# Performance work log

Measured on AMD Instinct MI355X. Metric: run time of the kernel, lower is better.

Reference implementation:

```python
import jax, jax.numpy as jnp
from jax import lax

D_MODEL = 1024
BATCH = 8
SEQ = 4096
DEPTH = 4
DEC_BATCH = 32
DEC_SEQ = 16
PAST_LEN = 2048

CHUNK = 64
Q_BLOCK = 128
N_MEM = 256
EPS = 1e-6
FOX_HEADS = 16
FOX_HEAD_DIM = D_MODEL // FOX_HEADS
FOX_WIDTH = FOX_HEADS * FOX_HEAD_DIM
FOX_IN = 3 * FOX_WIDTH + FOX_HEADS + FOX_WIDTH
FOX_SCALE = FOX_HEAD_DIM ** -0.5
MLA_HEADS = 16
MLA_NOPE = 64
MLA_ROPE = 32
MLA_V = 64
MLA_Q_LORA = 384
MLA_KV_LORA = 256
MLA_DOWN = MLA_Q_LORA + MLA_KV_LORA + MLA_ROPE
MLA_SCALE = (MLA_NOPE + MLA_ROPE) ** -0.5
ROPE_THETA = 10000.0
X_HEADS = 4
X_HEAD_DIM = D_MODEL // X_HEADS
X_WIDTH = X_HEADS * X_HEAD_DIM
X_SCALE = X_HEAD_DIM ** -0.5
D_FF = ((8 * D_MODEL + 3 * 256 - 1) // (3 * 256)) * 256
N_FOX = (DEPTH + 1) // 2
N_MLA = DEPTH // 2


def rms_normalize(x):
    x32 = x.astype(jnp.float32)
    return (x32 * lax.rsqrt(jnp.mean(x32 * x32, axis=-1, keepdims=True) + EPS)).astype(x.dtype)


def rmsnorm(x, g):
    return rms_normalize(x) * g


def rope(x, pos):
    half = x.shape[-1] // 2
    inv = ROPE_THETA ** (-jnp.arange(half, dtype=jnp.float32) / half)
    ang = pos.astype(jnp.float32)[:, None] * inv[None, :]
    if x.ndim == 4:
        ang = ang[:, None, :]
    cos, sin = jnp.cos(ang), jnp.sin(ang)
    x1 = x[..., :half].astype(jnp.float32)
    x2 = x[..., half:].astype(jnp.float32)
    return jnp.concatenate([x1 * cos - x2 * sin, x1 * sin + x2 * cos], axis=-1).astype(x.dtype)


def masked_softmax(scores, mask):
    return jax.nn.softmax(jnp.where(mask, scores, -jnp.inf), axis=-1)


def sweep_query_blocks(block_fn, q_arrays, q_pos):
    t = q_pos.shape[0]
    if t <= Q_BLOCK:
        return block_fn(*q_arrays, q_pos)
    nb = t // Q_BLOCK
    blocks = tuple(jnp.moveaxis(a.reshape((a.shape[0], nb, Q_BLOCK) + a.shape[2:]), 1, 0) for a in q_arrays)
    out = lax.map(lambda args: block_fn(*args), blocks + (q_pos.reshape(nb, Q_BLOCK),))
    out = jnp.moveaxis(out, 0, 1)
    return out.reshape((out.shape[0], t) + out.shape[3:])


def fox_mixer(h, q_pos, past, w_in, b_f, w_out):
    b, t, _ = h.shape
    proj = h @ w_in
    q, k, v, f_pre, gate = jnp.split(proj, [FOX_WIDTH, 2 * FOX_WIDTH, 3 * FOX_WIDTH, 3 * FOX_WIDTH + FOX_HEADS], axis=-1)
    q = q.reshape(b, t, FOX_HEADS, FOX_HEAD_DIM)
    k = k.reshape(b, t, FOX_HEADS, FOX_HEAD_DIM)
    v = v.reshape(b, t, FOX_HEADS, FOX_HEAD_DIM)
    logf = jax.nn.log_sigmoid((f_pre + b_f).astype(jnp.float32))
    if past is None:
        k_all, v_all, lf_all, k_pos = k, v, logf, q_pos
    else:
        k_all = jnp.concatenate([past[0], k], axis=1)
        v_all = jnp.concatenate([past[1], v], axis=1)
        lf_all = jnp.concatenate([past[2].astype(jnp.float32), logf], axis=1)
        k_pos = jnp.arange(k_all.shape[1], dtype=jnp.int32)
    cum = jnp.cumsum(lf_all, axis=1)
    ck = jnp.moveaxis(cum, 1, 2)[:, :, None, :]
    cq_all = cum[:, -t:]

    def block(qb, cqb, pq):
        s = jnp.einsum('bqhd,bkhd->bhqk', qb, k_all).astype(jnp.float32) * FOX_SCALE
        s = s + jnp.moveaxis(cqb, 1, 2)[..., None] - ck
        mask = k_pos[None, :] <= pq[:, None]
        p = masked_softmax(s, mask).astype(v_all.dtype)
        return jnp.einsum('bhqk,bkhd->bqhd', p, v_all)

    o = sweep_query_blocks(block, (q, cq_all), q_pos)
    o = o.reshape(b, t, FOX_WIDTH) * jax.nn.sigmoid(gate)
    return o @ w_out, (k, v, logf.astype(h.dtype))


def mla_mixer(h, q_pos, past, w_a, g_q, g_kv, w_qb, w_kvb, w_out):
    b, t, _ = h.shape
    a = h @ w_a
    c_q, c_kv, k_r = jnp.split(a, [MLA_Q_LORA, MLA_Q_LORA + MLA_KV_LORA], axis=-1)
    q = (rmsnorm(c_q, g_q) @ w_qb).reshape(b, t, MLA_HEADS, MLA_NOPE + MLA_ROPE)
    q_nope, q_rope = jnp.split(q, [MLA_NOPE], axis=-1)
    q_rope = rope(q_rope, q_pos)
    c_kv = rmsnorm(c_kv, g_kv)
    k_r = rope(k_r, q_pos)
    if past is None:
        ckv_all, kr_all, k_pos = c_kv, k_r, q_pos
    else:
        ckv_all = jnp.concatenate([past[0], c_kv], axis=1)
        kr_all = jnp.concatenate([past[1], k_r], axis=1)
        k_pos = jnp.arange(ckv_all.shape[1], dtype=jnp.int32)
    kv = (ckv_all @ w_kvb).reshape(b, ckv_all.shape[1], MLA_HEADS, MLA_NOPE + MLA_V)
    k_nope, v = jnp.split(kv, [MLA_NOPE], axis=-1)
    k_chunk = k_pos // CHUNK

    def block(qn, qr, pq):
        s = (jnp.einsum('bqhn,bkhn->bhqk', qn, k_nope)
             + jnp.einsum('bqhr,bkr->bhqk', qr, kr_all)).astype(jnp.float32) * MLA_SCALE
        mask = k_chunk[None, :] <= (pq // CHUNK)[:, None]
        p = masked_softmax(s, mask).astype(v.dtype)
        return jnp.einsum('bhqk,bkhd->bqhd', p, v)

    o = sweep_query_blocks(block, (q_nope, q_rope), q_pos)
    return o.reshape(b, t, MLA_HEADS * MLA_V) @ w_out, (c_kv, k_r)


def memory_kv(mem, g_mem, w_x_kv):
    m_l = rms_normalize(mem)[None] * g_mem[:, None, None, :]
    kv = jnp.einsum('lbnd,lde->lbne', m_l, w_x_kv)
    k, v = jnp.split(kv, 2, axis=-1)
    shp = (DEPTH, mem.shape[0], mem.shape[1], X_HEADS, X_HEAD_DIM)
    return k.reshape(shp), v.reshape(shp)


def cross_attn(h, mk, mv, w_q, w_o):
    b, t, _ = h.shape
    q = (h @ w_q).reshape(b, t, X_HEADS, X_HEAD_DIM)
    s = jnp.einsum('bqhd,bkhd->bhqk', q, mk).astype(jnp.float32) * X_SCALE
    p = jax.nn.softmax(s, axis=-1).astype(mv.dtype)
    o = jnp.einsum('bhqk,bkhd->bqhd', p, mv).reshape(b, t, X_WIDTH)
    return o @ w_o


def swiglu(h, w_gu, w_down):
    g, u = jnp.split(h @ w_gu, 2, axis=-1)
    return (jax.nn.silu(g) * u) @ w_down


def trunk(x, q_pos, fox_past, mla_past, mem_k, mem_v,
          g_mix, g_cross, g_ffn, g_final,
          w_fox_in, b_fox_f, w_fox_out,
          w_mla_a, g_mla_q, g_mla_kv, w_mla_qb, w_mla_kvb, w_mla_out,
          w_x_q, w_x_o, w_ffn_gu, w_ffn_down):
    fox_k, fox_v, fox_lf, mla_c, mla_r = [], [], [], [], []
    for i in range(DEPTH):
        j = i // 2
        h = rmsnorm(x, g_mix[i])
        if i % 2 == 0:
            past = None if fox_past is None else (fox_past[0][j], fox_past[1][j], fox_past[2][j])
            o, st = fox_mixer(h, q_pos, past, w_fox_in[j], b_fox_f[j], w_fox_out[j])
            fox_k.append(st[0]); fox_v.append(st[1]); fox_lf.append(st[2])
        else:
            past = None if mla_past is None else (mla_past[0][j], mla_past[1][j])
            o, st = mla_mixer(h, q_pos, past, w_mla_a[j], g_mla_q[j], g_mla_kv[j],
                              w_mla_qb[j], w_mla_kvb[j], w_mla_out[j])
            mla_c.append(st[0]); mla_r.append(st[1])
        x = x + o
        x = x + cross_attn(rmsnorm(x, g_cross[i]), mem_k[i], mem_v[i], w_x_q[i], w_x_o[i])
        x = x + swiglu(rmsnorm(x, g_ffn[i]), w_ffn_gu[i], w_ffn_down[i])
    y = rmsnorm(x, g_final)
    return y, jnp.stack(fox_k), jnp.stack(fox_v), jnp.stack(fox_lf), jnp.stack(mla_c), jnp.stack(mla_r)


def setup_inputs(seed: int = 0) -> dict:
    key = jax.random.key(seed)
    ks = iter(jax.random.split(key, 40))
    f32 = jnp.float32

    def nrm(shape, scale=1.0):
        return jax.random.normal(next(ks), shape, f32) * scale

    def gain(shape):
        return 1.0 + 0.05 * nrm(shape)

    d = D_MODEL
    return {
        "x_prompt": nrm((BATCH, SEQ, d)),
        "x_sample": nrm((DEC_BATCH, DEC_SEQ, d)),
        "mem_prompt": nrm((BATCH, N_MEM, d)),
        "cache_fox_k": nrm((N_FOX, DEC_BATCH, PAST_LEN, FOX_HEADS, FOX_HEAD_DIM)),
        "cache_fox_v": nrm((N_FOX, DEC_BATCH, PAST_LEN, FOX_HEADS, FOX_HEAD_DIM)),
        "cache_fox_logf": jax.nn.log_sigmoid(3.0 + 0.5 * nrm((N_FOX, DEC_BATCH, PAST_LEN, FOX_HEADS))),
        "cache_mla_ckv": nrm((N_MLA, DEC_BATCH, PAST_LEN, MLA_KV_LORA)),
        "cache_mla_krope": nrm((N_MLA, DEC_BATCH, PAST_LEN, MLA_ROPE)),
        "cache_mem_k": nrm((DEPTH, DEC_BATCH, N_MEM, X_HEADS, X_HEAD_DIM)),
        "cache_mem_v": nrm((DEPTH, DEC_BATCH, N_MEM, X_HEADS, X_HEAD_DIM)),
        "g_mix": gain((DEPTH, d)),
        "g_cross": gain((DEPTH, d)),
        "g_mem": gain((DEPTH, d)),
        "g_ffn": gain((DEPTH, d)),
        "g_final": gain((d,)),
        "w_fox_in": nrm((N_FOX, d, FOX_IN), d ** -0.5),
        "b_fox_f": 3.0 + 0.5 * nrm((N_FOX, FOX_HEADS)),
        "w_fox_out": nrm((N_FOX, FOX_WIDTH, d), FOX_WIDTH ** -0.5),
        "w_mla_a": nrm((N_MLA, d, MLA_DOWN), d ** -0.5),
        "g_mla_q": gain((N_MLA, MLA_Q_LORA)),
        "g_mla_kv": gain((N_MLA, MLA_KV_LORA)),
        "w_mla_qb": nrm((N_MLA, MLA_Q_LORA, MLA_HEADS * (MLA_NOPE + MLA_ROPE)), MLA_Q_LORA ** -0.5),
        "w_mla_kvb": nrm((N_MLA, MLA_KV_LORA, MLA_HEADS * (MLA_NOPE + MLA_V)), MLA_KV_LORA ** -0.5),
        "w_mla_out": nrm((N_MLA, MLA_HEADS * MLA_V, d), (MLA_HEADS * MLA_V) ** -0.5),
        "w_x_q": nrm((DEPTH, d, X_WIDTH), d ** -0.5),
        "w_x_kv": nrm((DEPTH, d, 2 * X_WIDTH), d ** -0.5),
        "w_x_o": nrm((DEPTH, X_WIDTH, d), X_WIDTH ** -0.5),
        "w_ffn_gu": nrm((DEPTH, d, 2 * D_FF), d ** -0.5),
        "w_ffn_down": nrm((DEPTH, D_FF, d), D_FF ** -0.5),
    }


def reference(x_prompt, x_sample, mem_prompt, cache_fox_k, cache_fox_v, cache_fox_logf,
              cache_mla_ckv, cache_mla_krope, cache_mem_k, cache_mem_v,
              g_mix, g_cross, g_mem, g_ffn, g_final,
              w_fox_in, b_fox_f, w_fox_out,
              w_mla_a, g_mla_q, g_mla_kv, w_mla_qb, w_mla_kvb, w_mla_out,
              w_x_q, w_x_kv, w_x_o, w_ffn_gu, w_ffn_down):
    mem_k_p, mem_v_p = memory_kv(mem_prompt, g_mem, w_x_kv)
    pos_p = jnp.arange(x_prompt.shape[1], dtype=jnp.int32)
    y_prompt, fk_p, fv_p, fl_p, mc_p, mr_p = trunk(
        x_prompt, pos_p, None, None, mem_k_p, mem_v_p,
        g_mix, g_cross, g_ffn, g_final, w_fox_in, b_fox_f, w_fox_out,
        w_mla_a, g_mla_q, g_mla_kv, w_mla_qb, w_mla_kvb, w_mla_out,
        w_x_q, w_x_o, w_ffn_gu, w_ffn_down)
    past_len = cache_fox_k.shape[2]
    pos_s = past_len + jnp.arange(x_sample.shape[1], dtype=jnp.int32)
    y_sample, fk_s, fv_s, fl_s, mc_s, mr_s = trunk(
        x_sample, pos_s, (cache_fox_k, cache_fox_v, cache_fox_logf), (cache_mla_ckv, cache_mla_krope),
        cache_mem_k, cache_mem_v,
        g_mix, g_cross, g_ffn, g_final, w_fox_in, b_fox_f, w_fox_out,
        w_mla_a, g_mla_q, g_mla_kv, w_mla_qb, w_mla_kvb, w_mla_out,
        w_x_q, w_x_o, w_ffn_gu, w_ffn_down)
    return (y_prompt, y_sample,
            fk_p, fv_p, fl_p, mc_p, mr_p, mem_k_p, mem_v_p,
            fk_s, fv_s, fl_s, mc_s, mr_s)
```

## Files before the change

### kernel.hip

```cpp
#include <hip/hip_runtime.h>
#include <cstdint>
#include <cstdio>
#include <cmath>

constexpr int D = 1024, MP = 32768, MS = 512, MT = MP + MS, SEQ = 4096, NBP = 8, NBS = 32, DSEQ = 16, PAST = 2048, NMEM = 256;
constexpr int DFF = 2816, KPAD = 2112;
constexpr float EPS = 1e-6f, LOG2E = 1.4426950408889634f;
constexpr float C2_FOX = 0.125f * LOG2E, C2_MLA = 0.10206207261596575f * LOG2E, C2_X = 0.0625f * LOG2E;

constexpr size_t O_Y = 0;
constexpr size_t O_FKP = (size_t)MT * D;
constexpr size_t O_FVP = O_FKP + (size_t)2 * MP * 1024;
constexpr size_t O_FLP = O_FVP + (size_t)2 * MP * 1024;
constexpr size_t O_MCP = O_FLP + (size_t)2 * MP * 16;
constexpr size_t O_MRP = O_MCP + (size_t)2 * MP * 256;
constexpr size_t O_MKP = O_MRP + (size_t)2 * MP * 32;
constexpr size_t O_MVP = O_MKP + (size_t)4 * 2048 * 1024;
constexpr size_t O_FKS = O_MVP + (size_t)4 * 2048 * 1024;
constexpr size_t O_FVS = O_FKS + (size_t)2 * MS * 1024;
constexpr size_t O_FLS = O_FVS + (size_t)2 * MS * 1024;
constexpr size_t O_MCS = O_FLS + (size_t)2 * MS * 16;
constexpr size_t O_MRS = O_MCS + (size_t)2 * MS * 256;
constexpr size_t O_END = O_MRS + (size_t)2 * MS * 32;

// ... 593 lines not shown
    } else {
#pragma unroll
        for (int b2 = 0; b2 < 2; ++b2) { p[b2][0] = f32x16{}; p[b2][1] = f32x16{}; }
    }
    bf16x8 qx[2][2];
    if (MODE) {
#pragma unroll
        for (int b2 = 0; b2 < 2; ++b2) { qx[b2][0] = *(const LAS bf16x8*)(qrl + (b2 * 2) * 1024); qx[b2][1] = *(const LAS bf16x8*)(qrl + (b2 * 2 + 1) * 1024); } }
#pragma unroll
    for (int d0 = 0; d0 < ND0; ++d0) { const bf16x8 k0 = *(const LAS bf16x8*)(kp + d0 * 2048), k1 = *(const LAS bf16x8*)(kp + d0 * 2048 + 512);
#pragma unroll
        for (int b2 = 0; b2 < 2; ++b2) { const bf16x8 qv = (d0 < 4) ? qr[b2][d0 & 3] : qx[b2][d0 & 1];
            p[b2][0] = __builtin_amdgcn_mfma_f32_32x32x16_bf16(k0, qv, p[b2][0], 0, 0, 0); p[b2][1] = __builtin_amdgcn_mfma_f32_32x32x16_bf16(k1, qv, p[b2][1], 0, 0, 0); } }
    if (MODE == 0 && DIAG) {
#pragma unroll
        for (int b2 = 0; b2 < 2; ++b2) { const int qrel = 32 * b2 + r32;
#pragma unroll
            for (int r = 0; r < 16; ++r) { const int kv = 4 * hi + (r & 3) + 8 * (r >> 2); if (kv > qrel) p[b2][0][r] = -INFINITY; if (kv + 32 > qrel) p[b2][1][r] = -INFINITY; } } }
    asm volatile("s_nop 15\n\ts_nop 7" : "+v"(p[0][0]), "+v"(p[0][1]), "+v"(p[1][0]), "+v"(p[1][1]));
#if FA_PROBE_VALU
    { float dd[8];
#pragma unroll
      for (int i = 0; i < 8; ++i) dd[i] = m[0] + (float)i;
#pragma unroll
      for (int k = 0; k < FA_PROBE_VALU; ++k)
#pragma unroll
        for (int i = 0; i < 8; ++i) dd[i] = ex2(dd[i]);
#pragma unroll
      for (int i = 0; i < 8; ++i) asm volatile("" :: "v"(dd[i])); }
#endif
#pragma unroll
    for (int b2 = 0; b2 < 2; ++b2) {
        const float rm = rowmax_a(p[b2][0], p[b2][1]);
        const float mn = max2f(m[b2], rm), alpha = ex2(m[b2] - mn); m[b2] = mn;
        typedef float f32x2s __attribute__((ext_vector_type(2))); f32x2s sa2 = {0.f, 0.f};
#pragma unroll
        for (int r = 0; r < 16; ++r) { p[b2][0][r] = ex2(p[b2][0][r] - mn); p[b2][1][r] = ex2(p[b2][1][r] - mn); sa2 += (f32x2s){p[b2][0][r], p[b2][1][r]}; }
        l[b2] = l[b2] * alpha + (sa2[0] + sa2[1]);
#pragma unroll
        for (int r = 0; r < 16; ++r) { o[b2][0][r] *= alpha; o[b2][1][r] *= alpha; }
        pw[b2][0] = (u32x4){pk2(p[b2][0][0], p[b2][0][1]), pk2(p[b2][0][2], p[b2][0][3]), pk2(p[b2][0][4], p[b2][0][5]), pk2(p[b2][0][6], p[b2][0][7])};
        pw[b2][1] = (u32x4){pk2(p[b2][0][8], p[b2][0][9]), pk2(p[b2][0][10], p[b2][0][11]), pk2(p[b2][0][12], p[b2][0][13]), pk2(p[b2][0][14], p[b2][0][15])};
        pw[b2][2] = (u32x4){pk2(p[b2][1][0], p[b2][1][1]), pk2(p[b2][1][2], p[b2][1][3]), pk2(p[b2][1][4], p[b2][1][5]), pk2(p[b2][1][6], p[b2][1][7])};
        pw[b2][3] = (u32x4){pk2(p[b2][1][8], p[b2][1][9]), pk2(p[b2][1][10], p[b2][1][11]), pk2(p[b2][1][12], p[b2][1][13]), pk2(p[b2][1][14], p[b2][1][15])};
    }
}
__device__ __forceinline__ void tile_pv(const LAS char* vp, f32x16 (&o)[2][2], const u32x4 (&pw)[2][4]) {
#pragma unroll
    for (int d0 = 0; d0 < 2; ++d0)
#pragma unroll
        for (int ks = 0; ks < 4; ++ks) { const s16x4 lo = vtr(vp + d0 * 4096 + ks * 1024), hi4 = vtr(vp + d0 * 4096 + ks * 1024 + 512);
            const bf16x8 vf = (bf16x8){lo[0], lo[1], lo[2], lo[3], hi4[0], hi4[1], hi4[2], hi4[3]};
#pragma unroll
            for (int b2 = 0; b2 < 2; ++b2) o[b2][d0] = __builtin_amdgcn_mfma_f32_32x32x16_bf16(vf, __builtin_bit_cast(bf16x8, pw[b2][ks]), o[b2][d0], 0, 0, 0); }
}
template <int MODE> __device__ __forceinline__ void unit2(const Args& A, long rowbase, int qb, LAS char* lds, unsigned lds0) {
    constexpr int ND0 = MODE ? 6 : 4;
    const int tid = pg8::pg8_tid(), lane = tid & 63, r32 = lane & 31, hi = lane >> 5; const int wid = __builtin_amdgcn_readfirstlane(tid >> 6);
    const int q0 = qb * 512, NT = q0 / 64 + 8, nt_w = q0 / 64 + wid + 1;
    bf16x8 qr[2][4];
    LAS char* qrl = lds + L_QR2 + wid * 4096 + lane * 16;
#pragma unroll
    for (int b2 = 0; b2 < 2; ++b2) { const bf16* Qw = A.Q + (rowbase + q0 + wid * 64 + b2 * 32 + r32) * A.qpitch + A.qcol + hi * 8;
#pragma unroll
        for (int d0 = 0; d0 < 4; ++d0) qr[b2][d0] = *(const bf16x8*)(Qw + d0 * 16);
        if (MODE) { *(LAS bf16x8*)(qrl + (b2 * 2) * 1024) = *(const bf16x8*)(Qw + 64); *(LAS bf16x8*)(qrl + (b2 * 2 + 1) * 1024) = *(const bf16x8*)(Qw + 80); } }
    const int koff = lane * A.kpitch + A.kcol + wid * 8, k2off = lane * 32 + (wid & 3) * 8, voff = (16 * (wid & 3) + (lane >> 2)) * A.vpitch + A.vcol + (wid >> 2) * 32 + (lane & 3) * 8;
    const bf16* Kb = A.K + rowbase * A.kpitch; const bf16* K2b = MODE ? A.K2 + rowbase * 32 : nullptr; const bf16* Vb = A.V + rowbase * A.vpitch;
#define FA_DMA(t, slot) do { \
        int ko_ = koff, k2o_ = k2off, vo_ = voff; asm volatile("" : "+v"(ko_), "+v"(k2o_), "+v"(vo_)); \
        glds16(Kb + (long)(t) * 64 * A.kpitch + ko_, (unsigned)__builtin_amdgcn_readfirstlane(lds0 + L_K + (slot) * KSLOT + wid * 1024)); \
        if (MODE && wid < 4) glds16(K2b + (long)(t) * 64 * 32 + k2o_, (unsigned)__builtin_amdgcn_readfirstlane(lds0 + L_K + (slot) * KSLOT + (8 + wid) * 1024)); \
        glds16(Vb + (long)(t) * 64 * A.vpitch + vo_, (unsigned)__builtin_amdgcn_readfirstlane(lds0 + L_V + ((t) % 3) * VSLOT + wid * 1024)); \
        if (!MODE && wid == 4) glds4(A.CB + (t) * 64 + lane, (unsigned)__builtin_amdgcn_readfirstlane(lds0 + L_CB2 + (slot) * 256)); } while (0)
    LAS float* wsf = (LAS float*)(lds + L_WS2) + wid * 128;
    const LAS char* kp0 = lds + L_K + hi * 1024 + r32 * 16;
    const LAS char* vp0 = lds + L_V + ((lane >> 4) & 1) * 32 + (lane & 3) * 8 + (4 * hi + ((lane & 15) >> 2)) * 64;
    float m[2] = {-1e30f, -1e30f}, l[2] = {0.f, 0.f}; f32x16 o[2][2];
// ... 457 lines not shown
    for (int row = gw; row < MT; row += NGW) { const f32x4 s4 = *(const f32x4*)((const float*)(ws + WS_SSQKV) + (size_t)row * 4);
        const float r = rsqrtf(((s4[0] + s4[1]) + (s4[2] + s4[3])) * (1.0f / 256.0f) + EPS);
        const f32x4 v = *(const f32x4*)((const float*)(ws + WS_CKVU) + (size_t)row * 256 + 4 * lane) * r * g;
        if (row < MP) *(f32x4*)(a->out + O_MCP + ((size_t)L * MP + row) * 256 + 4 * lane) = v;
        else { const int rs = row - MP, bs = rs >> 4, t = rs & 15; *(f32x4*)(a->out + O_MCS + ((size_t)L * MS + rs) * 256 + 4 * lane) = v;
            (void)bs; (void)t; } }
}
__device__ __forceinline__ void final_phase(KAP a, int gw, int NGW, int lane) {
    for (int row = gw; row < MT; row += NGW) { const float r = ssq_rstd16((const float*)(a->ws + WS_SSQ), row); float* y = a->out + (size_t)row * 1024; const bf16* x = (const bf16*)(a->ws + WS_XB) + (size_t)row * 1024;
#pragma unroll
        for (int j = 0; j < 4; ++j) { const f32x4 g = *(const f32x4*)(a->in[I_GFINAL] + 256 * j + 4 * lane); const u32x2 w = *(const u32x2*)(x + 256 * j + 4 * lane);
            const f32x4 xv = (f32x4){__builtin_bit_cast(float, w.x << 16), __builtin_bit_cast(float, w.x & 0xffff0000u), __builtin_bit_cast(float, w.y << 16), __builtin_bit_cast(float, w.y & 0xffff0000u)};
            *(f32x4*)(y + 256 * j + 4 * lane) = xv * r * g; } }
}

__device__ __forceinline__ void foxs_item(KAP a, int L, int it, LAS unsigned char* lds, int wid, int lane) {
    unsigned char* ws = a->ws; const int pair = it * 2 + (wid >> 2), b = pair >> 4, h = pair & 15, sp = wid & 3, g = lane >> 4, li = lane & 15;
    const float* ck = a->in[I_CFK] + (size_t)L * 32 * 2048 * 1024 + ((size_t)b * 2048 * 16 + h) * 64;
    const float* cv = a->in[I_CFV] + (size_t)L * 32 * 2048 * 1024 + ((size_t)b * 2048 * 16 + h) * 64;
    const float* cbs = (const float*)(ws + WS_CBS) + (size_t)pair * 2080;
    const bf16* QF = (const bf16*)(ws + WS_QF); const bf16* KF = (const bf16*)(ws + WS_KF); const bf16* VF = (const bf16*)(ws + WS_VF);
    const size_t srow = (size_t)MP + b * 16;
    bf16x8 qf[2];
#pragma unroll
    for (int d0 = 0; d0 < 2; ++d0) qf[d0] = *(const bf16x8*)(QF + (srow + li) * 1024 + h * 64 + 32 * d0 + 8 * g);
    float m = -1e30f, l = 0.f; f32x4 o[4];
#pragma unroll
    for (int db = 0; db < 4; ++db) o[db] = (f32x4){0.f, 0.f, 0.f, 0.f};
    const int kv0 = 512 * sp;
    auto kl = [&](int s, int blk, int d0) -> bf16x8 { const float* p = ck + (size_t)(kv0 + 32 * s + 16 * blk + li) * 1024 + 32 * d0 + 8 * g; return a16::cvt8(*(const f32x4*)p, *(const f32x4*)(p + 4)); };
    auto vl = [&](int s, int db) -> bf16x8 { const float* p = cv + (size_t)(kv0 + 32 * s + 4 * g) * 1024 + 16 * db + li;
        const f32x4 x = (f32x4){p[0], p[1024], p[2048], p[3072]}, y = (f32x4){p[16 * 1024], p[17 * 1024], p[18 * 1024], p[19 * 1024]}; return a16::cvt8(x, y); };
    auto sf = [&](int s, f32x4& sA, f32x4& sB) { const float* p = cbs + kv0 + 32 * s + 4 * g; sA += *(const f32x4*)p; sB += *(const f32x4*)(p + 16); };
    a16::steps<2, 4>(0, 16, qf, kl, vl, sf, m, l, o, lane);
    if (sp == 3) {
        auto kl2 = [&](int, int blk, int d0) -> bf16x8 { bf16x8 z = {0, 0, 0, 0, 0, 0, 0, 0}; if (blk == 0) z = *(const bf16x8*)(KF + (srow + li) * 1024 + h * 64 + 32 * d0 + 8 * g); return z; };
        auto vl2 = [&](int, int db) -> bf16x8 { const bf16* p = VF + (srow + 4 * g) * 1024 + h * 64 + 16 * db + li;
            const u32x4 w = (u32x4){(unsigned)p[0] | ((unsigned)p[1024] << 16), (unsigned)p[2048] | ((unsigned)p[3072] << 16), 0u, 0u}; return __builtin_bit_cast(bf16x8, w); };
        auto sf2 = [&](int, f32x4& sA, f32x4& sB) { const f32x4 bb = *(const f32x4*)(cbs + 2048 + 4 * g);
#pragma unroll
            for (int r = 0; r < 4; ++r) { sA[r] = (4 * g + r > li) ? -INFINITY : sA[r] + bb[r]; sB[r] = -INFINITY; } };
        a16::steps<2, 4>(0, 1, qf, kl2, vl2, sf2, m, l, o, lane);
    }
    LAS float* PO = (LAS float*)(lds + RING_OFF) + wid * 1024; LAS float* PM = (LAS float*)(lds + RING_OFF + 32768) + wid * 32;
#pragma unroll
    for (int db = 0; db < 4; ++db)
#pragma unroll
        for (int r = 0; r < 4; ++r) PO[(4 * g + r) * 64 + 16 * db + li] = o[db][r];
    if (g == 0) { PM[li] = m; PM[16 + li] = l; }
    __syncthreads();
    {
        const int w0 = (wid >> 2) * 4, db = wid & 3; const bf16* GF = (const bf16*)(ws + WS_GF); bf16* OF = (bf16*)(ws + WS_OM);
#pragma unroll
        for (int r = 0; r < 4; ++r) { const int q = 4 * g + r; float mm = -1e30f;
#pragma unroll
            for (int s2 = 0; s2 < 4; ++s2) mm = __builtin_fmaxf(mm, ((LAS float*)(lds + RING_OFF + 32768) + (w0 + s2) * 32)[q]);
            float num = 0.f, den = 0.f;
#pragma unroll
            for (int s2 = 0; s2 < 4; ++s2) { LAS float* pm = (LAS float*)(lds + RING_OFF + 32768) + (w0 + s2) * 32; const float wgt = ex2(pm[q] - mm);
                num += wgt * ((LAS float*)(lds + RING_OFF) + (w0 + s2) * 1024)[q * 64 + 16 * db + li]; den += wgt * pm[16 + q]; }
            const size_t idx = (srow + q) * 1024 + h * 64 + 16 * db + li;
            OF[idx] = (bf16)(pk2(num / den * bf2f(GF[idx]), 0.f) & 0xffffu); }
    }
    __syncthreads();
}
__device__ __forceinline__ void mlas_qprime(KAP a, int L, int it, LAS unsigned char* lds, int wid, int lane) {
    unsigned char* ws = a->ws; const int b = (it < 256) ? (it >> 3) : (it - 256), c = (it < 256) ? (it & 7) : 8, g = lane >> 4, li = lane & 15;
// ... 66 lines not shown
#pragma unroll
            for (int u = 0; u < 4; ++u) { const bool on = s0 + u < nks; a[u] = on ? *(const bf16x8*)(ap + 32 * (s0 + u)) : z;
#pragma unroll
                for (int nb = 0; nb < 4; ++nb) b[u][nb] = on ? *(const bf16x8*)(bp + (size_t)nb * 16 * K + 32 * (s0 + u)) : z; }
#pragma unroll
            for (int u = 0; u < 4; ++u)
#pragma unroll
                for (int nb = 0; nb < 4; ++nb) acc[nb] = a16::mfma16(a[u], b[u][nb], acc[nb]); }
#pragma unroll
        for (int nb = 0; nb < 4; ++nb)
#pragma unroll
            for (int r = 0; r < 4; ++r) part[wave * 1024 + (4 * g + r) * 64 + 16 * nb + li] = acc[nb][r];
        __syncthreads();
        const int e = (2 * wave + (lane >> 5)) * 64 + 2 * (lane & 31); float s0v = 0.f, s1v = 0.f;
#pragma unroll
        for (int w = 0; w < 8; ++w) { const f32x2v_t v = *(const LAS f32x2v_t*)(part + w * 1024 + e); s0v += v[0]; s1v += v[1]; }
        epi(MP + 16 * rb + 2 * wave + (lane >> 5), 64 * cg + 2 * (lane & 31), cg, s0v, s1v);
        __syncthreads(); }
}
template <int K> __device__ __forceinline__ void thin_resid(KAP a, const bf16* A, const bf16* Bt, int first, LAS unsigned char* lds, int vcu, int G, int wave, int lane) {
    unsigned char* ws = a->ws; const float* xs = a->in[I_XS] - (size_t)MP * 1024; bf16* XB = (bf16*)(ws + WS_XB); float* SSQ = (float*)(ws + WS_SSQ);
    thin_tiles<K>(A, Bt, lds, vcu, G, wave, lane, [&](int row, int col, int cg, float v0, float v1) {
        const size_t o = (size_t)row * 1024 + col; float x0, x1;
        if (first) { const f32x2v_t xo = *(const f32x2v_t*)(xs + o); x0 = xo[0]; x1 = xo[1]; } else { const unsigned w = *(const unsigned*)(XB + o); x0 = __builtin_bit_cast(float, w << 16); x1 = __builtin_bit_cast(float, w & 0xffff0000u); }
        x0 += v0; x1 += v1; *(unsigned*)(XB + o) = pk2(x0, x1);
        float sq = x0 * x0 + x1 * x1; sq += __shfl_xor(sq, 1); sq += __shfl_xor(sq, 2); sq += __shfl_xor(sq, 4); sq += __shfl_xor(sq, 8); sq += __shfl_xor(sq, 16);
        if ((lane & 31) == 0) SSQ[(size_t)row * 16 + cg] = sq; });
}
__device__ __forceinline__ void thin_xq(KAP a, const bf16* Bt, LAS unsigned char* lds, int vcu, int G, int wave, int lane) {
    unsigned char* ws = a->ws; const bf16* XB = (const bf16*)(ws + WS_XB); bf16* QX = (bf16*)(ws + WS_QX); const float* SSQ = (const float*)(ws + WS_SSQ);
    thin_tiles<1024>(XB, Bt, lds, vcu, G, wave, lane, [&](int row, int col, int, float v0, float v1) {
        const float rs = ssq_rstd16(SSQ, row) * C2_X; *(unsigned*)(QX + (size_t)row * 1024 + col) = pk2(v0 * rs, v1 * rs); });
}

constexpr int NPH = 41;
struct Ctx { int lane, wave, G, bx, vcu, gw, NGW; };
__device__ __forceinline__ Ctx mk_ctx() { Ctx c; const int tid = pg8::pg8_tid(); c.lane = tid & 63; c.wave = __builtin_amdgcn_readfirstlane(tid >> 6); int G_ = gridDim.x, bx_ = blockIdx.x; asm volatile("" : "+s"(G_), "+s"(bx_)); c.G = G_; c.bx = bx_;
    c.vcu = (c.G % 8 == 0) ? (c.bx % 8) * (c.G / 8) + c.bx / 8 : c.bx; c.gw = c.vcu * NWAVES + c.wave; c.NGW = c.G * NWAVES; return c; }
#define RSX(ws) pg8::RowScale{(const float*)((ws) + WS_SSQ), 16, 4, 1.0f / 1024.0f}
#define PHASE __device__ __noinline__ void
#define FATPH __device__ __forceinline__ void
__device__ __forceinline__ unsigned char* ws_ptr() { GAS unsigned char* w = (GAS unsigned char*)KA->ws; asm volatile("" : "+s"(w)); return (unsigned char*)w; }
#define WSB(off) ((const bf16*)(ws_ptr() + (off)))
__device__ __forceinline__ const float* in_ptr(int i) { GAS const float* w = (GAS const float*)KA->in[i]; asm volatile("" : "+s"(w)); return (const float*)w; }
__device__ __forceinline__ float* out_ptr() { GAS float* w = (GAS float*)KA->out; asm volatile("" : "+s"(w)); return (float*)w; }

FATPH ph_prologue(KAP a, LAS unsigned char* lds, int pmask) { const Ctx c = mk_ctx(); p0_prologue(a, lds, c.gw, c.NGW, c.wave, c.lane, pmask); __syncthreads(); }
FATPH ph_memkv(LAS unsigned char* lds) { const Ctx c = mk_ctx(); unsigned char* ws = ws_ptr(); float* out = out_ptr();
    pg8::Gemm g{WSB(WS_MB), WSB(WS_WXKV), 2048, 8192, 1024}; pg8::StaticOrder S; S.init(2048, 8192, c.G, c.bx);
    pg8::EpiMemKV E{out + O_MKP, out + O_MVP, (bf16*)(ws + WS_MKB), (bf16*)(ws + WS_MVB)};
    pg8::gemm_phase<pg8::EpiMemKV, pg8::StaticOrder, true, true>(lds + RING_OFF, g, S, E); }
FATPH ph_fox_in(LAS unsigned char* lds, int L) { const Ctx c = mk_ctx(); unsigned char* ws = ws_ptr(); float* out = out_ptr();
    pg8::Gemm g{WSB(WS_XB), WSB(WS_WFI) + (size_t)L * 4352 * 1024, MT, 4352, 1024}; pg8::StaticOrder S; S.init(MT, 4352, c.G, c.bx);
    pg8::EpiFoxIn E{RSX(ws), ws, out, in_ptr(I_BFF) + L * 16, L};
    pg8::gemm_phase<pg8::EpiFoxIn, pg8::StaticOrder, true, true>(lds + RING_OFF, g, S, E); }
FATPH ph_fox_sample(KAP a, LAS unsigned char* lds, int L) { const Ctx c = mk_ctx(); LAS float* red = (LAS float*)(lds + RING_OFF + 65536);
    for (int it = c.vcu; it < 256; it += c.G) { cum_local_sample(a, L, 2 * it, red, c.wave, c.lane); cum_local_sample(a, L, 2 * it + 1, red, c.wave, c.lane); foxs_item(a, L, it, lds, c.wave, c.lane); } }
__device__ __forceinline__ void unit2_of(int e, int& bh, int& qb) { bh = e >> 3; const int k = e & 7, s = (k >> 2) & 1, ii = k & 3, j = 2 * s + (ii >> 1); qb = (ii & 1) ? 7 - j : j; }
__device__ __forceinline__ void unit_of(int e, int& bh, int& qb) { bh = e >> 4; const int k = e & 15, s = (k >> 3) & 1, ii = k & 7, j = 2 * (ii >> 1) + s; qb = (ii & 1) ? 15 - j : j; }
FATPH ph_fox_attn(LAS unsigned char* lds, unsigned lds0) { const Ctx c = mk_ctx(); unsigned char* ws = ws_ptr();
    for (int e0 = c.vcu * 4; e0 < 1024; e0 += c.G * 4) {
        __syncthreads(); cum_local_prompt(KA, e0 >> 3, (LAS float*)(lds + RING_OFF + 65536), c.wave, c.lane);
        for (int i = 0; i < 4; ++i) { int bh, qb; unit2_of(e0 + i, bh, qb); const int b = bh >> 4, h = bh & 15;
            fa::Args A{WSB(WS_QF), 1024, h * 64, WSB(WS_KF), 1024, h * 64, nullptr, WSB(WS_VF), 1024, h * 64, (bf16*)(ws + WS_OM), h * 64,
                       WSB(WS_GF), (const float*)(ws + WS_CB) + (size_t)bh * 4096};
            fa::unit2<0>(A, (long)b * 4096, qb, (LAS char*)(lds + RING_OFF), lds0 + RING_OFF); } } }
template <bool ABLK = false>
FATPH ph_resid(LAS unsigned char* lds, const bf16* A, const bf16* Bt, int K, int first, int dummy = 0) { const Ctx c = mk_ctx(); unsigned char* ws = ws_ptr();
    pg8::Gemm g{A, Bt, MP, 1024, K}; pg8::StaticOrder S; S.init(MP, 1024, c.G, c.bx);
    pg8::EpiResid E{KA->in[I_XP], KA->in[I_XS], first, dummy ? (bf16*)(ws + WS_R1 + (size_t)MT * 4096) : (bf16*)(ws + WS_XB), dummy ? (float*)(ws + WS_R1 + (size_t)MT * 6144) : (float*)(ws + WS_SSQ)};
    pg8::gemm_phase<pg8::EpiResid, pg8::StaticOrder, true, true, ABLK>(lds + RING_OFF, g, S, E); }
FATPH ph_scale_gemm(LAS unsigned char* lds, const bf16* A, const bf16* Bt, int M, int N, int K, const float* ssq, int stride, int ngrp, float inv_n, bf16* O, float scale) { const Ctx c = mk_ctx();
    pg8::Gemm g{A, Bt, M, N, K}; pg8::StaticOrder S; S.init(M, N, c.G, c.bx);
    pg8::EpiScaleBf16 E{pg8::RowScale{ssq, stride, ngrp, inv_n}, O, N, scale};
    pg8::gemm_phase<pg8::EpiScaleBf16, pg8::StaticOrder, true, true>(lds + RING_OFF, g, S, E); }
FATPH ph_cross(LAS unsigned char* lds, unsigned lds0, int layer) { const Ctx c = mk_ctx(); unsigned char* ws = ws_ptr();
    const bf16* QX = WSB(WS_QX); bf16* OX = (bf16*)(ws + WS_OM);
    const bool bal = (c.G == 256); const int nu = bal ? (c.vcu < 128 ? 1 : 3) : 2, ub = bal ? (c.vcu < 128 ? c.vcu : 128 + 3 * (c.vcu - 128)) : c.vcu * 2;
    for (int u0 = ub; u0 < 512; u0 += (bal ? 512 : c.G * 2))
        for (int i = 0; i < nu; ++i) { const int u = u0 + i, bh = u >> 4, qb = u & 15, b = bh >> 2, h = bh & 3; const size_t ko = ((size_t)layer * 2048 + b * 256) * 1024 + h * 256;
            xa::unit<false>(WSB(WS_MKB) + ko, WSB(WS_MVB) + ko, 1024, QX, OX, (size_t)b * 4096 + qb * 256, h * 256, 32, false, (LAS char*)(lds + RING_OFF), lds0 + RING_OFF); }
    for (int e = c.vcu; e < 128; e += c.G) { const int bs = e >> 2, h = e & 3; const size_t ko = ((size_t)(layer * 32 + bs) * 256) * 1024 + h * 256;
        xa::unit<true>(in_ptr(I_CMK) + ko, in_ptr(I_CMV) + ko, 1024, QX, OX, (size_t)MP + bs * 16, h * 256, 16, true, (LAS char*)(lds + RING_OFF), lds0 + RING_OFF); } }
FATPH ph_gu(LAS unsigned char* lds, int layer) { const Ctx c = mk_ctx(); unsigned char* ws = ws_ptr();
    pg8::Gemm g{WSB(WS_XB), WSB(WS_WGU) + (size_t)layer * 5632 * 1024, MT, 5632, 1024}; pg8::StaticOrder S; S.init(MT, 5632, c.G, c.bx);
    pg8::EpiSwiglu E{RSX(ws), (bf16*)(ws + WS_HB)}; pg8::gemm_phase<pg8::EpiSwiglu, pg8::StaticOrder, true, true>(lds + RING_OFF, g, S, E); }
FATPH ph_gu_null(LAS unsigned char* lds, int layer) { const Ctx c = mk_ctx();
    pg8::Gemm g{WSB(WS_XB), WSB(WS_WGU) + (size_t)layer * 5632 * 1024, MT, 5632, 1024}; pg8::StaticOrder S; S.init(MT, 5632, c.G, c.bx);
    pg8::EpiNull E{}; pg8::gemm_phase<pg8::EpiNull, pg8::StaticOrder, true, true>(lds + RING_OFF, g, S, E); }
FATPH ph_mla_a(LAS unsigned char* lds, int L) { const Ctx c = mk_ctx(); unsigned char* ws = ws_ptr(); float* out = out_ptr();
    pg8::Gemm g{WSB(WS_XB), WSB(WS_WMA) + (size_t)L * 768 * 1024, MT, 768, 1024}; pg8::StaticOrder S; S.init(MT, 768, c.G, c.bx);
    pg8::EpiMlaA E{RSX(ws), (float*)(ws + WS_CKVU), (bf16*)(ws + WS_CKVUB), (float*)(ws + WS_SSQKV), (bf16*)(ws + WS_CQ), (float*)(ws + WS_SSQQ), (bf16*)(ws + WS_KRB),
                   out + O_MRP + (size_t)L * MP * 32, out + O_MRS + (size_t)L * MS * 32, (const float*)(ws + WS_ROPC), (const float*)(ws + WS_ROPS)};
    pg8::gemm_phase<pg8::EpiMlaA, pg8::StaticOrder, true, true>(lds + RING_OFF, g, S, E); }
PHASE ph_fixup(KAP a, int L) { const Ctx c = mk_ctx(); ckv_fixup(a, L, c.gw, c.NGW, c.lane); }
FATPH ph_mla_q(LAS unsigned char* lds, int L, int kq) { const Ctx c = mk_ctx(); unsigned char* ws = ws_ptr();
    pg8::Gemm g{WSB(WS_CQ), WSB(WS_WMQ) + (size_t)L * 1536 * 384, MT, 1536, kq}; pg8::StaticOrder S; S.init(MT, 1536, c.G, c.bx);
    pg8::EpiMlaQ E{pg8::RowScale{(const float*)(ws + WS_SSQQ), 8, 2, 1.0f / 384.0f}, (bf16*)(ws + WS_QM), (const float*)(ws + WS_ROPC), (const float*)(ws + WS_ROPS)};
    pg8::gemm_phase<pg8::EpiMlaQ, pg8::StaticOrder, true, false>(lds + RING_OFF, g, S, E); }
// ... 8 lines not shown
FATPH ph_mla_comb(LAS unsigned char* lds, int L) { const Ctx c = mk_ctx(); mlas_combine(KA, L, lds, c.gw, c.NGW, c.wave, c.lane); }
PHASE ph_thin_resid(KAP a, LAS unsigned char* lds, const bf16* A, const bf16* Bt, int K, int first) { const Ctx c = mk_ctx(); if (K == 1024) thin_resid<1024>(a, A, Bt, first, lds, c.vcu, c.G, c.wave, c.lane); else thin_resid<DFF>(a, A, Bt, first, lds, c.vcu, c.G, c.wave, c.lane); }
PHASE ph_thin_xq(KAP a, LAS unsigned char* lds, const bf16* Bt) { const Ctx c = mk_ctx(); thin_xq(a, Bt, lds, c.vcu, c.G, c.wave, c.lane); }
PHASE ph_final(KAP a) { const Ctx c = mk_ctx(); final_phase(a, c.gw, c.NGW, c.lane); }
PHASE ph_grid_bar(GAS unsigned* barw, unsigned x, volatile LAS unsigned* st) { XcdBarrier b; b.bar = (unsigned*)barw; b.x = x; b.st = st; xcd_barrier(b); }

__global__ void __launch_bounds__(NWAVES * 64, 2) fwd_kernel(KArgs args) {
    extern __shared__ __attribute__((aligned(16))) unsigned char lds_raw[];
    LAS unsigned char* lds = (LAS unsigned char*)lds_raw;
    volatile LAS unsigned* MISC = (volatile LAS unsigned*)(lds + MISC_OFF);
    const int tid = threadIdx.x;
    const unsigned lds0 = (unsigned)(uintptr_t)lds_raw;
    for (int u = tid; u < (LDS_BYTES - LDSCTL_OFF) / 4; u += NWAVES * 64) ((LAS unsigned*)(lds + LDSCTL_OFF))[u] = 0u;
    __syncthreads();
    const XcdBarrier bar = xcd_barrier_post((unsigned*)(args.ws + WS_CTL) + CW_BAR, MISC + 8);
    const int lo = args.ph_lo, hi = args.ph_hi;
#ifndef DBG_DOUBLE
#define DBG_DOUBLE 0
#endif
#ifndef DBG_P0_AGAIN
#define DBG_P0_AGAIN 0
#endif
#define REP(bit) for (int rep_ = 0; rep_ < ((DBG_DOUBLE & (bit)) ? 2 : 1); ++rep_)
#define IN(k) (lo <= (k) && (k) < hi)
#define SEAM(k) do { if (IN(k) && IN((k) + 1)) { REP(256) ph_grid_bar((GAS unsigned*)bar.bar, bar.x, bar.st); } } while (0)
    if (IN(0)) { ph_prologue(KA, lds, 0x7f); if (DBG_P0_AGAIN) ph_prologue(KA, lds, DBG_P0_AGAIN); }
    SEAM(0);
    if (IN(1)) ph_memkv(lds);
    SEAM(1);
    for (int L = 0; L < 2; ++L) {
        const int pb = 2 + 19 * L;
        if (IN(pb)) { REP(8) ph_fox_in(lds, L); }
        SEAM(pb);
        if (IN(pb + 2)) { REP(64) ph_fox_sample(KA, lds, L); REP(32) ph_fox_attn(lds, lds0); }
        SEAM(pb + 2);
        if (IN(pb + 3)) { ph_thin_resid(KA, lds, WSB(WS_OM), WSB(WS_WFO) + (size_t)L * 1024 * 1024, 1024, L == 0); if (DBG_DOUBLE & 512) ph_resid(lds, WSB(WS_OM), WSB(WS_WFO) + (size_t)L * 1024 * 1024, 1024, L == 0, 1); ph_resid(lds, WSB(WS_OM), WSB(WS_WFO) + (size_t)L * 1024 * 1024, 1024, L == 0); }
        SEAM(pb + 3);
        for (int sub = 0; sub < 2; ++sub) {
            const int layer = 2 * L + sub, cb = pb + 4 + 10 * sub;
            if (sub == 1) {
                if (IN(pb + 9)) ph_mla_a(lds, L);
                SEAM(pb + 9);
                if (IN(pb + 10)) { ph_fixup(KA, L); ph_mla_q(lds, L, 384);
                    ph_scale_gemm(lds, WSB(WS_CKVUB), WSB(WS_WMKV) + (size_t)L * 2048 * 256, MP, 2048, 256, (const float*)(ws_ptr() + WS_SSQKV), 4, 1, 1.0f / 256.0f, (bf16*)(ws_ptr() + WS_KVM), 1.0f); }
                SEAM(pb + 10);
                if (IN(pb + 11)) { REP(128) ph_mla_sample(lds, lds0, L); REP(32) ph_mla_attn(lds, lds0); }
                SEAM(pb + 11);
                if (IN(pb + 12)) REP(16) ph_mla_comb(lds, L);
                SEAM(pb + 12);
                if (IN(pb + 13)) { ph_thin_resid(KA, lds, WSB(WS_OM), WSB(WS_WMO) + (size_t)L * 1024 * 1024, 1024, 0); if (DBG_DOUBLE & 512) ph_resid(lds, WSB(WS_OM), WSB(WS_WMO) + (size_t)L * 1024 * 1024, 1024, 0, 1); ph_resid(lds, WSB(WS_OM), WSB(WS_WMO) + (size_t)L * 1024 * 1024, 1024, 0); }
                SEAM(pb + 13);
            }
            if (IN(cb)) { ph_thin_xq(KA, lds, WSB(WS_WXQ) + (size_t)layer * 1024 * 1024); ph_scale_gemm(lds, WSB(WS_XB), WSB(WS_WXQ) + (size_t)layer * 1024 * 1024, MP, 1024, 1024, (const float*)(ws_ptr() + WS_SSQ), 16, 4, 1.0f / 1024.0f, (bf16*)(ws_ptr() + WS_QX), C2_X); }
            SEAM(cb);
            if (IN(cb + 1)) REP(2) ph_cross(lds, lds0, layer);
            SEAM(cb + 1);
            if (IN(cb + 2)) { ph_thin_resid(KA, lds, WSB(WS_OM), WSB(WS_WXO) + (size_t)layer * 1024 * 1024, 1024, 0); if (DBG_DOUBLE & 4096) ph_resid(lds, WSB(WS_OM), WSB(WS_WXO) + (size_t)layer * 1024 * 1024, 1024, 0, 1); ph_resid(lds, WSB(WS_OM), WSB(WS_WXO) + (size_t)layer * 1024 * 1024, 1024, 0); }
            SEAM(cb + 2);
            if (IN(cb + 3)) { if (DBG_DOUBLE & 1024) ph_gu_null(lds, layer); REP(8) ph_gu(lds, layer); }
            SEAM(cb + 3);
            if (IN(cb + 4)) { ph_thin_resid(KA, lds, WSB(WS_HB), WSB(WS_WDN) + (size_t)layer * 1024 * 2816, DFF, 0); if (DBG_DOUBLE & 2048) ph_resid<true>(lds, WSB(WS_HB), WSB(WS_WDN) + (size_t)layer * 1024 * 2816, DFF, 0, 1); ph_resid<true>(lds, WSB(WS_HB), WSB(WS_WDN) + (size_t)layer * 1024 * 2816, DFF, 0); }
            SEAM(cb + 4);
        }
    }
    if (IN(40)) ph_final(KA);
#undef IN
#undef SEAM
// ... 31 lines not shown
```

Baseline: 7.665 ms.

## Interleave FoX sample decode with prompt attention and prefetch cache tiles

Adds a fused FoX phase that interleaves the per-stream sample decode items (with their local cumulative-forget steps) among the prompt flash-attention units on each block. The goal is to balance load and overlap the latency-bound decode work with compute-bound prompt attention, instead of running the two back to back. The sample decode loop now double-buffers raw fp32 K/V cache loads one step ahead. The prompt softmax uses hand-written v_exp/v_add/v_mul inline asm to control instruction scheduling. These add register pressure and extra __syncthreads inside the mixed loop.

```diff
diff --git a/kernel.hip b/kernel.hip
--- a/kernel.hip
+++ b/kernel.hip
@@ -649,18 +649,22 @@
 #pragma unroll
     for (int b2 = 0; b2 < 2; ++b2) {
         const float rm = rowmax_a(p[b2][0], p[b2][1]);
-        const float mn = max2f(m[b2], rm), alpha = ex2(m[b2] - mn); m[b2] = mn;
-        typedef float f32x2s __attribute__((ext_vector_type(2))); f32x2s sa2 = {0.f, 0.f};
-#pragma unroll
-        for (int r = 0; r < 16; ++r) { p[b2][0][r] = ex2(p[b2][0][r] - mn); p[b2][1][r] = ex2(p[b2][1][r] - mn); sa2 += (f32x2s){p[b2][0][r], p[b2][1][r]}; }
-        l[b2] = l[b2] * alpha + (sa2[0] + sa2[1]);
-#pragma unroll
-        for (int r = 0; r < 16; ++r) { o[b2][0][r] *= alpha; o[b2][1][r] *= alpha; }
+        const float mn = max2f(m[b2], rm); float alpha = m[b2] - mn; asm("v_exp_f32 %0, %0\n\ts_nop 0" : "+v"(alpha)); m[b2] = mn;
+        float sa0 = 0.f, sa1 = 0.f;
+#pragma unroll
+        for (int r = 0; r < 16; r += 2) { float a = p[b2][0][r] - mn, b = p[b2][1][r] - mn, c = p[b2][0][r + 1] - mn, d = p[b2][1][r + 1] - mn;
+            asm("v_exp_f32 %0, %0\n\tv_exp_f32 %1, %1\n\tv_exp_f32 %2, %2\n\tv_exp_f32 %3, %3\n\tv_add_f32 %4, %4, %0\n\tv_add_f32 %5, %5, %1\n\tv_add_f32 %4, %4, %2\n\tv_add_f32 %5, %5, %3"
+                : "+v"(a), "+v"(b), "+v"(c), "+v"(d), "+v"(sa0), "+v"(sa1));
+            p[b2][0][r] = a; p[b2][1][r] = b; p[b2][0][r + 1] = c; p[b2][1][r + 1] = d; }
+        l[b2] = l[b2] * alpha + (sa0 + sa1);
+#pragma unroll
+        for (int r = 0; r < 16; ++r) { float t0 = o[b2][0][r], t1 = o[b2][1][r]; asm("v_mul_f32 %0, %0, %1" : "+v"(t0) : "v"(alpha)); asm("v_mul_f32 %0, %0, %1" : "+v"(t1) : "v"(alpha)); o[b2][0][r] = t0; o[b2][1][r] = t1; }
         pw[b2][0] = (u32x4){pk2(p[b2][0][0], p[b2][0][1]), pk2(p[b2][0][2], p[b2][0][3]), pk2(p[b2][0][4], p[b2][0][5]), pk2(p[b2][0][6], p[b2][0][7])};
         pw[b2][1] = (u32x4){pk2(p[b2][0][8], p[b2][0][9]), pk2(p[b2][0][10], p[b2][0][11]), pk2(p[b2][0][12], p[b2][0][13]), pk2(p[b2][0][14], p[b2][0][15])};
         pw[b2][2] = (u32x4){pk2(p[b2][1][0], p[b2][1][1]), pk2(p[b2][1][2], p[b2][1][3]), pk2(p[b2][1][4], p[b2][1][5]), pk2(p[b2][1][6], p[b2][1][7])};
         pw[b2][3] = (u32x4){pk2(p[b2][1][8], p[b2][1][9]), pk2(p[b2][1][10], p[b2][1][11]), pk2(p[b2][1][12], p[b2][1][13]), pk2(p[b2][1][14], p[b2][1][15])};
     }
+    asm volatile("s_nop 1" : "+v"(o[0][0]), "+v"(o[0][1]), "+v"(o[1][0]), "+v"(o[1][1]));
 }
 __device__ __forceinline__ void tile_pv(const LAS char* vp, f32x16 (&o)[2][2], const u32x4 (&pw)[2][4]) {
 #pragma unroll
@@ -1184,7 +1188,46 @@
     auto vl = [&](int s, int db) -> bf16x8 { const float* p = cv + (size_t)(kv0 + 32 * s + 4 * g) * 1024 + 16 * db + li;
         const f32x4 x = (f32x4){p[0], p[1024], p[2048], p[3072]}, y = (f32x4){p[16 * 1024], p[17 * 1024], p[18 * 1024], p[19 * 1024]}; return a16::cvt8(x, y); };
     auto sf = [&](int s, f32x4& sA, f32x4& sB) { const float* p = cbs + kv0 + 32 * s + 4 * g; sA += *(const f32x4*)p; sB += *(const f32x4*)(p + 16); };
-    a16::steps<2, 4>(0, 16, qf, kl, vl, sf, m, l, o, lane);
+    {
+        auto kraw = [&](int s, f32x4 (&kr)[8]) {
+#pragma unroll
+            for (int blk = 0; blk < 2; ++blk)
+#pragma unroll
+                for (int d0 = 0; d0 < 2; ++d0) { const float* p = ck + (size_t)(kv0 + 32 * s + 16 * blk + li) * 1024 + 32 * d0 + 8 * g; kr[(blk * 2 + d0) * 2] = *(const f32x4*)p; kr[(blk * 2 + d0) * 2 + 1] = *(const f32x4*)(p + 4); } };
+        auto vraw = [&](int s, f32x4 (&vr)[8]) {
+#pragma unroll
+            for (int db = 0; db < 4; ++db) { const float* p = cv + (size_t)(kv0 + 32 * s + 4 * g) * 1024 + 16 * db + li;
+                vr[2 * db] = (f32x4){p[0], p[1024], p[2048], p[3072]}; vr[2 * db + 1] = (f32x4){p[16 * 1024], p[17 * 1024], p[18 * 1024], p[19 * 1024]}; } };
+        auto step = [&](int s, const f32x4 (&kc)[8], const f32x4 (&vc)[8]) {
+            f32x4 sA = {0.f, 0.f, 0.f, 0.f}, sB = {0.f, 0.f, 0.f, 0.f};
+#pragma unroll
+            for (int d0 = 0; d0 < 2; ++d0) { sA = a16::mfma16(a16::cvt8(kc[d0 * 2], kc[d0 * 2 + 1]), qf[d0], sA); sB = a16::mfma16(a16::cvt8(kc[(2 + d0) * 2], kc[(2 + d0) * 2 + 1]), qf[d0], sB); }
+            sf(s, sA, sB);
+            float mx = __builtin_fmaxf(__builtin_fmaxf(__builtin_fmaxf(sA[0], sA[1]), __builtin_fmaxf(sA[2], sA[3])), __builtin_fmaxf(__builtin_fmaxf(sB[0], sB[1]), __builtin_fmaxf(sB[2], sB[3])));
+            mx = __builtin_fmaxf(mx, __shfl_xor(mx, 16)); mx = __builtin_fmaxf(mx, __shfl_xor(mx, 32));
+            const float mn = __builtin_fmaxf(m, mx), alpha = ex2(m - mn); m = mn;
+            f32x4 pA, pB;
+#pragma unroll
+            for (int r = 0; r < 4; ++r) { pA[r] = ex2(sA[r] - mn); pB[r] = ex2(sB[r] - mn); }
+            float ps = ((pA[0] + pA[1]) + (pA[2] + pA[3])) + ((pB[0] + pB[1]) + (pB[2] + pB[3]));
+            ps += __shfl_xor(ps, 16); ps += __shfl_xor(ps, 32);
+            l = l * alpha + ps;
+            const float a0 = __shfl(alpha, 4 * g), a1 = __shfl(alpha, 4 * g + 1), a2 = __shfl(alpha, 4 * g + 2), a3 = __shfl(alpha, 4 * g + 3);
+#pragma unroll
+            for (int db = 0; db < 4; ++db) { o[db][0] *= a0; o[db][1] *= a1; o[db][2] *= a2; o[db][3] *= a3; }
+            const u32x4 pw = (u32x4){pk2(pA[0], pA[1]), pk2(pA[2], pA[3]), pk2(pB[0], pB[1]), pk2(pB[2], pB[3])};
+            const bf16x8 pf = __builtin_bit_cast(bf16x8, pw);
+#pragma unroll
+            for (int db = 0; db < 4; ++db) o[db] = a16::mfma16(pf, a16::cvt8(vc[2 * db], vc[2 * db + 1]), o[db]); };
+        f32x4 ka[8], va[8], kb[8], vb[8]; kraw(0, ka); vraw(0, va);
+#pragma unroll 1
+        for (int s = 0; s < 16; s += 2) {
+            kraw(s + 1, kb); vraw(s + 1, vb);
+            step(s, ka, va);
+            const int sn = (s < 14) ? s + 2 : 15; kraw(sn, ka); vraw(sn, va);
+            step(s + 1, kb, vb);
+        }
+    }
     if (sp == 3) {
         auto kl2 = [&](int, int blk, int d0) -> bf16x8 { bf16x8 z = {0, 0, 0, 0, 0, 0, 0, 0}; if (blk == 0) z = *(const bf16x8*)(KF + (srow + li) * 1024 + h * 64 + 32 * d0 + 8 * g); return z; };
         auto vl2 = [&](int, int db) -> bf16x8 { const bf16* p = VF + (srow + 4 * g) * 1024 + h * 64 + 16 * db + li;
@@ -1317,6 +1360,9 @@
     thin_tiles<1024>(XB, Bt, lds, vcu, G, wave, lane, [&](int row, int col, int, float v0, float v1) {
         const float rs = ssq_rstd16(SSQ, row) * C2_X; *(unsigned*)(QX + (size_t)row * 1024 + col) = pk2(v0 * rs, v1 * rs); });
 }
+#ifndef DBG_DOUBLE
+#define DBG_DOUBLE 0
+#endif
 
 constexpr int NPH = 41;
 struct Ctx { int lane, wave, G, bx, vcu, gw, NGW; };
@@ -1350,6 +1396,18 @@
             fa::Args A{WSB(WS_QF), 1024, h * 64, WSB(WS_KF), 1024, h * 64, nullptr, WSB(WS_VF), 1024, h * 64, (bf16*)(ws + WS_OM), h * 64,
                        WSB(WS_GF), (const float*)(ws + WS_CB) + (size_t)bh * 4096};
             fa::unit2<0>(A, (long)b * 4096, qb, (LAS char*)(lds + RING_OFF), lds0 + RING_OFF); } } }
+FATPH ph_fox_mix(KAP a, LAS unsigned char* lds, unsigned lds0, int L) { const Ctx c = mk_ctx(); unsigned char* ws = ws_ptr(); LAS float* red = (LAS float*)(lds + RING_OFF + 65536);
+    const int pos = (c.vcu >> 1) % 5;
+    for (int e0 = c.vcu * 4, it = c.vcu; e0 < 1024 || it < 256; e0 += c.G * 4, it += c.G) {
+        if (e0 < 1024) { __syncthreads(); cum_local_prompt(a, e0 >> 3, red, c.wave, c.lane); }
+#pragma unroll 1
+        for (int i = 0; i < 5; ++i) {
+            if (i == pos && it < 256) { const Ctx c2 = mk_ctx(); int itv = it; asm volatile("" : "+s"(itv));
+                __syncthreads(); cum_local_sample(a, L, 2 * itv, red, c2.wave, c2.lane); cum_local_sample(a, L, 2 * itv + 1, red, c2.wave, c2.lane); foxs_item(a, L, itv, lds, c2.wave, c2.lane); __syncthreads(); }
+            if (i < 4 && e0 < 1024) { int ev = e0 + i; asm volatile("" : "+s"(ev)); int bh, qb; unit2_of(ev, bh, qb); const int b = bh >> 4, h = bh & 15;
+                fa::Args A{WSB(WS_QF), 1024, h * 64, WSB(WS_KF), 1024, h * 64, nullptr, WSB(WS_VF), 1024, h * 64, (bf16*)(ws + WS_OM), h * 64,
+                           WSB(WS_GF), (const float*)(ws + WS_CB) + (size_t)bh * 4096};
+                fa::unit2<0>(A, (long)b * 4096, qb, (LAS char*)(lds + RING_OFF), lds0 + RING_OFF); } } } }
 template <bool ABLK = false>
 FATPH ph_resid(LAS unsigned char* lds, const bf16* A, const bf16* Bt, int K, int first, int dummy = 0) { const Ctx c = mk_ctx(); unsigned char* ws = ws_ptr();
     pg8::Gemm g{A, Bt, MP, 1024, K}; pg8::StaticOrder S; S.init(MP, 1024, c.G, c.bx);
@@ -1424,7 +1482,7 @@
         const int pb = 2 + 19 * L;
         if (IN(pb)) { REP(8) ph_fox_in(lds, L); }
         SEAM(pb);
-        if (IN(pb + 2)) { REP(64) ph_fox_sample(KA, lds, L); REP(32) ph_fox_attn(lds, lds0); }
+        if (IN(pb + 2)) { if (DBG_DOUBLE & 96) { REP(64) ph_fox_sample(KA, lds, L); REP(32) ph_fox_attn(lds, lds0); } else ph_fox_mix(KA, lds, lds0, L); }
         SEAM(pb + 2);
         if (IN(pb + 3)) { ph_thin_resid(KA, lds, WSB(WS_OM), WSB(WS_WFO) + (size_t)L * 1024 * 1024, 1024, L == 0); if (DBG_DOUBLE & 512) ph_resid(lds, WSB(WS_OM), WSB(WS_WFO) + (size_t)L * 1024 * 1024, 1024, L == 0, 1); ph_resid(lds, WSB(WS_OM), WSB(WS_WFO) + (size_t)L * 1024 * 1024, 1024, L == 0); }
         SEAM(pb + 3);
```

Result: no change. 7.644 ms (-0.3%).
